# Kernel optimization log

Hardware: AMD Instinct MI355X
Metric: run time of the kernel (lower is better)

## Reference

```python
"""One inference step (DEPTH layers) of a hybrid causal decoder trunk: HGRN2 gated linear
recurrence (state expansion) in parallel with a chunked causal gMLP spatial-gating mixer,
merged by per-channel sigmoid gates, followed by a gated ConvFFN; sandwich RMSNorm on every sub-layer.

Inputs:
  x_prompt       (BATCH, SEQ, D_MODEL)       new sequences, positions 0..SEQ-1
  x_sample       (DEC_BATCH, DEC_SEQ, D_MODEL) new tokens at positions PAST_LEN..PAST_LEN+DEC_SEQ-1
  state_hgrn     (DEPTH, DEC_BATCH, H_A, DK_A, DV_A)   HGRN2 recurrent matrix state after PAST_LEN tokens
  cache_ffn_conv (DEPTH, DEC_BATCH, CONV_W-1, 2*D_FF)  last CONV_W-1 up-projected FFN rows
  weights (stacked over DEPTH; lb_param has DEPTH+1 rows)
Output tuple:
  (y_prompt          (BATCH, SEQ, D_MODEL),
   y_sample          (DEC_BATCH, DEC_SEQ, D_MODEL),
   new_state_hgrn_prompt (DEPTH, BATCH, H_A, DK_A, DV_A),
   new_state_hgrn_sample (DEPTH, DEC_BATCH, H_A, DK_A, DV_A),
   new_conv_prompt   (DEPTH, BATCH, CONV_W-1, 2*D_FF),
   new_conv_sample   (DEPTH, DEC_BATCH, CONV_W-1, 2*D_FF),
   new_gmlp_v_sample (DEPTH, DEC_BATCH, DEC_SEQ, D_B))   normalised v rows of the chunk opened at PAST_LEN
"""
import jax, jax.numpy as jnp
from jax import lax
import numpy as np

D_MODEL = 1024
BATCH = 8
SEQ = 2048
DEPTH = 1
DEC_BATCH = 128
DEC_SEQ = 4

H_A = 8
DK_A = 128
DV_A = 64
D_QA = H_A * DK_A
D_VA = H_A * DV_A
HGRN_CHUNK = 64
H_B = 4
CH_B = 128
D_B = H_B * CH_B
CHUNK = 128
D_FF = 2816
CONV_W = 3
EPS = 1e-6

SIZES = (D_QA, D_QA, D_VA, D_VA, D_B, D_B, D_MODEL, D_MODEL)
D_IN = sum(SIZES)
SPLIT_IDX = tuple(int(s) for s in np.cumsum(SIZES)[:-1])


def rms_norm(x, g):
    xf = x.astype(jnp.float32)
    y = xf * lax.rsqrt(jnp.mean(xf * xf, axis=-1, keepdims=True) + EPS)
    return (y * g.astype(jnp.float32)).astype(x.dtype)


def layer_norm(x, g, b):
    xf = x.astype(jnp.float32)
    mu = jnp.mean(xf, axis=-1, keepdims=True)
    xc = xf - mu
    y = xc * lax.rsqrt(jnp.mean(xc * xc, axis=-1, keepdims=True) + EPS)
    return (y * g.astype(jnp.float32) + b.astype(jnp.float32)).astype(x.dtype)


def hgrn2_chunk(S, q, k, i, logf):
    C = q.shape[-2]
    b = jnp.cumsum(logf, axis=-2)
    causal = jnp.tril(jnp.ones((C, C), dtype=bool))
    diff = b[..., :, None, :] - b[..., None, :, :]
    decay = jnp.exp(jnp.where(causal[:, :, None], diff, -jnp.inf))
    scores = jnp.einsum('bhtk,bhtsk,bhsk->bhts', q, decay, k)
    o = jnp.einsum('bhts,bhsv->bhtv', scores, i) + jnp.einsum('bhtk,bhkv->bhtv', q * jnp.exp(b), S)
    b_last = b[..., -1:, :]
    S_new = jnp.exp(b_last[..., 0, :])[..., None] * S + jnp.einsum('bhsk,bhsv->bhkv', k * jnp.exp(b_last - b), i)
    return S_new, o


def hgrn2_mixer(q, f_logit, i, S0, lb):
    B, L, _ = q.shape
    qf = jax.nn.silu(q.astype(jnp.float32))
    f = lb + (1.0 - lb) * jax.nn.sigmoid(f_logit.astype(jnp.float32))
    logf = jnp.log(f)
    k = 1.0 - f
    heads = lambda t, d: t.reshape(B, L, H_A, d).transpose(0, 2, 1, 3)
    qh, kh, lfh = heads(qf, DK_A), heads(k, DK_A), heads(logf, DK_A)
    ih = heads(i.astype(jnp.float32), DV_A)
    C = HGRN_CHUNK if L % HGRN_CHUNK == 0 else L
    nc = L // C
    to_chunks = lambda t: jnp.moveaxis(t.reshape(B, H_A, nc, C, t.shape[-1]), 2, 0)
    S_fin, o = lax.scan(lambda S, xs: hgrn2_chunk(S, *xs), S0.astype(jnp.float32),
                        (to_chunks(qh), to_chunks(kh), to_chunks(ih), to_chunks(lfh)))
    o = jnp.moveaxis(o, 0, 2).reshape(B, H_A, L, DV_A).transpose(0, 2, 1, 3)
    return o, S_fin


def chunk_spatial_gate(u, vn, w_s, b_s):
    B, L, _ = u.shape
    c = min(L, CHUNK)
    n = L // c
    vg = vn.reshape(B, n, c, H_B, CH_B)
    w = jnp.tril(w_s[:, :c, :c])
    s = jnp.einsum('gts,bnsgc->bntgc', w, vg) + b_s[:, :c].T[None, None, :, :, None]
    return u * s.reshape(B, L, D_B)


def decoder_layer(x, S0, conv_prev, lb, mix_pre_g, w_in, hgrn_norm_g, gmlp_ln_g, gmlp_ln_b, w_s, b_s,
                  w_pa, w_pb, w_o, mix_post_g, ffn_pre_g, w_up, conv_w, conv_b, w_down, ffn_post_g):
    B, L, _ = x.shape
    xn = rms_norm(x, mix_pre_g)
    z = xn @ w_in
    q, f_logit, i, og, u, v, ga, gb = jnp.split(z, SPLIT_IDX, axis=-1)
    oa, S_new = hgrn2_mixer(q, f_logit, i, S0, lb)
    oa = rms_norm(oa.astype(x.dtype), hgrn_norm_g) * jax.nn.silu(og.reshape(B, L, H_A, DV_A))
    oa = oa.reshape(B, L, D_VA)
    vn = layer_norm(jax.nn.gelu(v), gmlp_ln_g, gmlp_ln_b)
    ob = chunk_spatial_gate(jax.nn.gelu(u), vn, w_s, b_s)
    h = jax.nn.sigmoid(ga) * (oa @ w_pa) + jax.nn.sigmoid(gb) * (ob @ w_pb)
    x = x + rms_norm(h @ w_o, mix_post_g)
    xn = rms_norm(x, ffn_pre_g)
    up = xn @ w_up
    hp = jnp.concatenate([conv_prev.astype(up.dtype), up], axis=1)
    conv = conv_b + sum(conv_w[j] * hp[:, j:j + L] for j in range(CONV_W))
    gate, val = jnp.split(conv, 2, axis=-1)
    x = x + rms_norm((jax.nn.gelu(gate) * val) @ w_down, ffn_post_g)
    return x, S_new, hp[:, -(CONV_W - 1):], vn


def setup_inputs(seed: int = 0) -> dict:
    key = jax.random.key(seed)
    ks = jax.random.split(key, 24)
    nrm = lambda k, shape, s: jax.random.normal(k, shape, jnp.float32) * s
    gain = lambda k, shape: 1.0 + 0.05 * jax.random.normal(k, shape, jnp.float32)
    return {
        'x_prompt': nrm(ks[0], (BATCH, SEQ, D_MODEL), 1.0),
        'x_sample': nrm(ks[1], (DEC_BATCH, DEC_SEQ, D_MODEL), 1.0),
        'state_hgrn': nrm(ks[2], (DEPTH, DEC_BATCH, H_A, DK_A, DV_A), 0.5),
        'cache_ffn_conv': nrm(ks[3], (DEPTH, DEC_BATCH, CONV_W - 1, 2 * D_FF), 1.0),
        'lb_param': nrm(ks[4], (DEPTH + 1, D_QA), 0.1),
        'mix_pre_g': gain(ks[5], (DEPTH, D_MODEL)),
        'w_in': nrm(ks[6], (DEPTH, D_MODEL, D_IN), D_MODEL ** -0.5),
        'hgrn_norm_g': gain(ks[7], (DEPTH, DV_A)),
        'gmlp_ln_g': gain(ks[8], (DEPTH, D_B)),
        'gmlp_ln_b': nrm(ks[9], (DEPTH, D_B), 0.02),
        'w_s': nrm(ks[10], (DEPTH, H_B, CHUNK, CHUNK), CHUNK ** -0.5),
        'b_s': 1.0 + nrm(ks[11], (DEPTH, H_B, CHUNK), 0.1),
        'w_pa': nrm(ks[12], (DEPTH, D_VA, D_MODEL), D_VA ** -0.5),
        'w_pb': nrm(ks[13], (DEPTH, D_B, D_MODEL), D_B ** -0.5),
        'w_o': nrm(ks[14], (DEPTH, D_MODEL, D_MODEL), D_MODEL ** -0.5),
        'mix_post_g': gain(ks[15], (DEPTH, D_MODEL)),
        'ffn_pre_g': gain(ks[16], (DEPTH, D_MODEL)),
        'w_up': nrm(ks[17], (DEPTH, D_MODEL, 2 * D_FF), D_MODEL ** -0.5),
        'conv_w': nrm(ks[18], (DEPTH, CONV_W, 2 * D_FF), CONV_W ** -0.5),
        'conv_b': nrm(ks[19], (DEPTH, 2 * D_FF), 0.02),
        'w_down': nrm(ks[20], (DEPTH, D_FF, D_MODEL), D_FF ** -0.5),
        'ffn_post_g': gain(ks[21], (DEPTH, D_MODEL)),
    }


def reference(x_prompt, x_sample, state_hgrn, cache_ffn_conv, lb_param, mix_pre_g, w_in, hgrn_norm_g,
              gmlp_ln_g, gmlp_ln_b, w_s, b_s, w_pa, w_pb, w_o, mix_post_g, ffn_pre_g, w_up, conv_w,
              conv_b, w_down, ffn_post_g):
    lb_all = jnp.cumsum(jax.nn.softmax(lb_param.astype(jnp.float32), axis=0), axis=0)
    yp, ys = x_prompt, x_sample
    sp_l, ss_l, cp_l, cs_l, vs_l = [], [], [], [], []
    S_zero = jnp.zeros((x_prompt.shape[0], H_A, DK_A, DV_A), jnp.float32)
    conv_zero = jnp.zeros((x_prompt.shape[0], CONV_W - 1, 2 * D_FF), x_prompt.dtype)
    for l in range(DEPTH):
        w = (mix_pre_g[l], w_in[l], hgrn_norm_g[l], gmlp_ln_g[l], gmlp_ln_b[l], w_s[l], b_s[l],
             w_pa[l], w_pb[l], w_o[l], mix_post_g[l], ffn_pre_g[l], w_up[l], conv_w[l], conv_b[l],
             w_down[l], ffn_post_g[l])
        yp, sp, cp, _ = decoder_layer(yp, S_zero, conv_zero, lb_all[l], *w)
        ys, ss, cs, vs = decoder_layer(ys, state_hgrn[l], cache_ffn_conv[l], lb_all[l], *w)
        sp_l.append(sp); ss_l.append(ss); cp_l.append(cp); cs_l.append(cs); vs_l.append(vs)
    return (yp, ys, jnp.stack(sp_l), jnp.stack(ss_l), jnp.stack(cp_l), jnp.stack(cs_l), jnp.stack(vs_l))
```

## Files before the change

kernel.hip:

```cpp
#include <hip/hip_runtime.h>
#include <cstdio>
#include <cstdint>
namespace pg8 {
#define PG8_LAS __attribute__((address_space(3)))
typedef unsigned short bf16_t;
typedef short bf16x8 __attribute__((ext_vector_type(8)));
typedef float f32x4 __attribute__((ext_vector_type(4)));
typedef unsigned u32x4 __attribute__((ext_vector_type(4)));
constexpr int BM = 256, BK = 64, HALF = 128, HTB = HALF * BK * 2  , STAGE_BYTES = 8 * HTB, NXCD = 8, WGM = 8;

__host__ __device__ __forceinline__ int lds_byte(int r, int c) { const int st = (r >> 4) * 2 + (c >> 5), rr = r & 15, cc = c & 31, ob = rr * 64 + cc * 2; return st * 1024 + (ob ^ (((ob >> 9) & 1) << 5)); }
__host__ __device__ __forceinline__ void stage_rc(int b, int& R, int& C) { const int st = b / 1024, sb = b % 1024, swz = sb ^ (((sb >> 9) & 1) << 5); R = (st >> 1) * 16 + swz / 64; C = (st & 1) * 32 + (swz % 64) / 2; }
__host__ __device__ __forceinline__ int perm32(int rho) { const int n = rho >> 4, i = rho & 15; return 8 * (i >> 2) + 4 * n + (i & 3); }

struct Unit { int pm, pn, ks; };
struct Gemm { const bf16_t* A; const bf16_t* Bt; int M, N, K, lda, ldb, ksl; };

struct StaticOrder {
    int nM, nN, nwg, G, c;
    __host__ __device__ void init(int M, int N, int G_, int c_) { nM = M / BM; nN = N / BM; nwg = nM * nN; G = G_; c = c_; }
    __host__ __device__ bool next(int i, Unit& u) const {
        const long L = (long)i * G + c; if (L >= nwg) return false;
        int wgid = (int)L; { const int q = nwg / NXCD, r = nwg % NXCD, xcd = wgid % NXCD, off = wgid / NXCD; wgid = (xcd < r ? xcd * (q + 1) : r * (q + 1) + (xcd - r) * q) + off; }
        const int nig = WGM * nN, gid = wgid / nig, fm = gid * WGM, gsz = (nM - fm) < WGM ? (nM - fm) : WGM;
// ... 6 lines not shown
typedef __bf16 bf16x2_t __attribute__((ext_vector_type(2)));
typedef float f32x2_t __attribute__((ext_vector_type(2)));
__device__ __forceinline__ unsigned cvt_pk_bf16(float lo, float hi) { const f32x2_t v = {lo, hi}; const bf16x2_t b = __builtin_convertvector(v, bf16x2_t); return __builtin_bit_cast(unsigned, b); }
typedef float f32x2 __attribute__((ext_vector_type(2)));
__device__ __forceinline__ f32x2 gelu_pk(f32x2 v) {
    const f32x2 av = __builtin_elementwise_abs(v), d = av * 0.2316418882f + 1.0f;
    f32x2 t; t.x = __builtin_amdgcn_rcpf(d.x); t.y = __builtin_amdgcn_rcpf(d.y);
    f32x2 q = t * 0.5307027145f + (-0.7265760135f); q = q * t + 0.7107068705f; q = q * t + (-0.142248368f); q = q * t + 0.127414796f; q = q * t;
    const f32x2 s = (v * v) * (-0.72134752044f);
    f32x2 e; e.x = __builtin_amdgcn_exp2f(s.x); e.y = __builtin_amdgcn_exp2f(s.y);
    const f32x2 m = v * (q * e), r = v - m;
    f32x2 o; o.x = v.x < 0.f ? m.x : r.x; o.y = v.y < 0.f ? m.y : r.y; return o;
}

template <int ACT  > struct EpiBf16 {
    static constexpr bool PERM = true, AFTER_DRAIN = false; static_assert(ACT == 0 || ACT == 1, "EpiBf16: ACT is 0 (none) or 1 (gelu_pk)");
    bf16_t* O; int ldc; const float* bias; int split_cols; size_t split_stride; float scale0;
    __device__ __forceinline__ void operator()(const f32x4 (&acc)[2][2][4][2], const Unit& u, int wr, int wc, int fr, int fq) const {
        const int row0 = u.pm * BM + wr * 64 + fr; int colt = u.pn * BM; bf16_t* base = O;
        float sc = 1.f; if (split_cols) { const int t = colt / split_cols; base += (size_t)t * split_stride; colt -= t * split_cols; if (t == 0) sc = scale0; }
        const int col0 = colt + wc * 32 + 8 * fq, bcol0 = u.pn * BM + wc * 32 + 8 * fq;
        f32x4 bv[2][2];
#pragma unroll
        for (int bj = 0; bj < 2; ++bj)
#pragma unroll
            for (int n = 0; n < 2; ++n) bv[bj][n] = bias ? *(const f32x4*)(bias + bcol0 + bj * HALF + 4 * n) : (f32x4){0.f, 0.f, 0.f, 0.f};
#pragma unroll
        for (int ai = 0; ai < 2; ++ai)
#pragma unroll
            for (int m = 0; m < 4; ++m) { bf16_t* rowp = base + (size_t)(row0 + ai * HALF + m * 16) * ldc + col0;
#pragma unroll
// ... 83 lines not shown
            PG8_LDA(At, 0, 1); PG8_STAGE(PG8_SA(0, 0), a2, voffA);
            PG8_BAR; PG8_WAIT_L(0); PG8_MMA(1, 0, At, B0); PG8_BAR; PG8_SCHED;
            PG8_STAGE(PG8_SB(0, 1), b2 + hstepB, voffB);
            PG8_WAIT_V(6); PG8_BAR; PG8_MMA(1, 1, At, B1); PG8_BAR;
            PG8_LDB(B0, 1, 0); PG8_SCHED; PG8_LDA(At, 1, 0); PG8_STAGE(PG8_SA(0, 1), a2 + hstepA, voffA);
            PG8_WAIT_L(8); PG8_BAR; PG8_WAIT_L(0); PG8_MMA(0, 0, At, B0); PG8_BAR; PG8_SCHED;
            PG8_LDB(B1, 1, 1); PG8_STAGE(PG8_SB(1, 0), b3, voffB);
            PG8_BAR; PG8_WAIT_L(0); PG8_MMA(0, 1, At, B1); PG8_BAR;
            PG8_LDA(At, 1, 1); PG8_STAGE(PG8_SA(1, 0), a3, voffA);
            PG8_BAR; PG8_WAIT_L(0); PG8_MMA(1, 0, At, B0); PG8_BAR; PG8_SCHED;
            PG8_STAGE(PG8_SB(1, 1), b3 + hstepB, voffB);
            PG8_WAIT_V(6); PG8_BAR; PG8_MMA(1, 1, At, B1); PG8_BAR;
            }
        }
        if constexpr (ALIGN_EPI) { if (wr == 0) PG8_BAR; }
        if constexpr (!Epi::AFTER_DRAIN) { E(acc, cur, wr, wc, fr, fq); S.done(cur); }
        if (!has_next) break;
#pragma unroll
        for (int a = 0; a < 2; ++a)
#pragma unroll
            for (int b = 0; b < 2; ++b)
#pragma unroll
                for (int m = 0; m < 4; ++m)
#pragma unroll
                    for (int n = 0; n < 2; ++n) acc[a][b][m][n] = (f32x4){0.f, 0.f, 0.f, 0.f};
        cur = nxt; cA = nA; cB = nB; ++ui;
        if constexpr (ALIGN_EPI) { if (wr == 1) PG8_BAR; }
    }
    PG8_WAIT_V(0);
    if constexpr (!ALIGN_EPI) { if (wr == 0) PG8_BAR; }
    PG8_BAR;
    if constexpr (Epi::AFTER_DRAIN) { E.fused(acc, cur, wr, wc, fr, fq, lds, wid, lane); S.done(cur); }
#undef PG8_SA
#undef PG8_SB
#undef PG8_STAGE
#undef PG8_LDA
#undef PG8_LDB
#undef PG8_MMA
#undef PG8_WAIT_V
#undef PG8_WAIT_L
#undef PG8_BAR
#undef PG8_SCHED
}
struct EpiF32 {
    static constexpr bool PERM = false, AFTER_DRAIN = false;
    float* C; int ldc;
    __device__ __forceinline__ void operator()(const f32x4 (&acc)[2][2][4][2], const Unit& u, int wr, int wc, int fr, int fq) const {
        const int row0 = u.pm * BM + wr * 64 + fr, col0 = u.pn * BM + wc * 32 + 4 * fq;
#pragma unroll
        for (int ai = 0; ai < 2; ++ai)
#pragma unroll
            for (int m = 0; m < 4; ++m) { float* rowp = C + (size_t)(row0 + ai * HALF + m * 16) * ldc + col0;
#pragma unroll
                for (int bj = 0; bj < 2; ++bj)
#pragma unroll
                    for (int n = 0; n < 2; ++n) *(f32x4*)(rowp + bj * HALF + n * 16) = acc[ai][bj][m][n]; }
    }
};
__device__ __forceinline__ float bf_lo(unsigned w) { return __uint_as_float(w << 16); }
__device__ __forceinline__ float bf_hi(unsigned w) { return __uint_as_float(w & 0xffff0000u); }
__device__ __forceinline__ float sigm(float x) { return __builtin_amdgcn_rcpf(1.0f + __builtin_amdgcn_exp2f(-1.4426950408889634f * x)); }
template <int MODE> __device__ __forceinline__ float zact(float x, float lb) {
    if (MODE == 0) return x * sigm(x);
    if (MODE == 1) { const float f = lb + (1.0f - lb) * sigm(x); return 0.6931471805599453f * __builtin_amdgcn_logf(f); }
    if (MODE == 2) return x;
    if (MODE == 3) return x * sigm(1.5957691216057308f * (x + 0.044715f * x * x * x));
    return sigm(x);
}
template <int N> __device__ __forceinline__ float row_shr(float v) {
    return __builtin_bit_cast(float, __builtin_amdgcn_update_dpp(0, __builtin_bit_cast(int, v), 0x110 + N, 0xf, 0xf, true));
}
struct EpiZ {
    static constexpr bool PERM = true, AFTER_DRAIN = false;
    bf16_t* Z; const float* lb; bf16_t* ZX;
    template <int MODE> __device__ __forceinline__ void run(const f32x4 (&acc)[2][2][4][2], const Unit& u, int wr, int wc, int fr, int fq) const {
        const int row0 = u.pm * BM + wr * 64 + fr, col0 = u.pn * BM + wc * 32 + 8 * fq;
        f32x4 lv[2][2];
#pragma unroll
        for (int bj = 0; bj < 2; ++bj)
#pragma unroll
            for (int n = 0; n < 2; ++n) lv[bj][n] = (MODE == 1) ? *(const f32x4*)(lb + (col0 - 1024) + bj * HALF + 4 * n) : (f32x4){0.f, 0.f, 0.f, 0.f};
#pragma unroll
        for (int ai = 0; ai < 2; ++ai)
#pragma unroll
            for (int m = 0; m < 4; ++m) { bf16_t* rowp = Z + (size_t)(row0 + ai * HALF + m * 16) * 6144 + col0;
#pragma unroll
                for (int bj = 0; bj < 2; ++bj) { const f32x4 a = acc[ai][bj][m][0], b = acc[ai][bj][m][1]; const f32x4 l0 = lv[bj][0], l1 = lv[bj][1];
                    u32x4 w; w.x = cvt_pk_bf16(zact<MODE>(a[0], l0[0]), zact<MODE>(a[1], l0[1])); w.y = cvt_pk_bf16(zact<MODE>(a[2], l0[2]), zact<MODE>(a[3], l0[3]));
// ... 34 lines not shown
                        *(u32x2*)(ZX + r * 2048 + 1024 + kc0 + bj * HALF + 4 * n) = (u32x2){wH[m][0], wH[m][1]}; }
                    asm volatile("" ::: "memory");
                }
    }
    __device__ __forceinline__ void operator()(const f32x4 (&acc)[2][2][4][2], const Unit& u, int wr, int wc, int fr, int fq) const {
        const int pn = u.pn;
        if (pn < 4) run<0>(acc, u, wr, wc, fr, fq);
        else if (pn < 8) { if (u.pm < 64) run_hgrn(acc, u, wr, wc, fr, fq); else run<1>(acc, u, wr, wc, fr, fq); }
        else if (pn < 10) run<2>(acc, u, wr, wc, fr, fq);
        else if (pn < 12) run<0>(acc, u, wr, wc, fr, fq);
        else if (pn < 16) run<3>(acc, u, wr, wc, fr, fq);
        else run<4>(acc, u, wr, wc, fr, fq);
    }
};
struct EpiGateF32 {
    static constexpr bool PERM = true, AFTER_DRAIN = false;
    float* C; const bf16_t* Z; int gcol;
    __device__ __forceinline__ void operator()(const f32x4 (&acc)[2][2][4][2], const Unit& u, int wr, int wc, int fr, int fq) const {
        const int row0 = u.pm * BM + wr * 64 + fr, col0 = u.pn * BM + wc * 32 + 8 * fq;
#pragma unroll
        for (int ai = 0; ai < 2; ++ai)
#pragma unroll
            for (int m = 0; m < 4; ++m) { const size_t r = (size_t)(row0 + ai * HALF + m * 16);
#pragma unroll
                for (int bj = 0; bj < 2; ++bj) { const u32x4 gw = *(const u32x4*)(Z + r * 6144 + gcol + col0 + bj * HALF);
                    const f32x4 a = acc[ai][bj][m][0], b = acc[ai][bj][m][1];
                    f32x4 o0, o1; o0[0] = a[0] * bf_lo(gw.x); o0[1] = a[1] * bf_hi(gw.x); o0[2] = a[2] * bf_lo(gw.y); o0[3] = a[3] * bf_hi(gw.y);
                    o1[0] = b[0] * bf_lo(gw.z); o1[1] = b[1] * bf_hi(gw.z); o1[2] = b[2] * bf_lo(gw.w); o1[3] = b[3] * bf_hi(gw.w);
                    float* p = C + r * 1024 + col0 + bj * HALF; *(f32x4*)p = o0; *(f32x4*)(p + 4) = o1; } }
    }
};
struct EpiComb {
    static constexpr bool PERM = true, AFTER_DRAIN = false;
    bf16_t* H; const float* Hf; const bf16_t* Z; int gcol;
    __device__ __forceinline__ void operator()(const f32x4 (&acc)[2][2][4][2], const Unit& u, int wr, int wc, int fr, int fq) const {
        const int row0 = u.pm * BM + wr * 64 + fr, col0 = u.pn * BM + wc * 32 + 8 * fq;
#pragma unroll
        for (int ai = 0; ai < 2; ++ai)
#pragma unroll
            for (int m = 0; m < 4; ++m) { const size_t r = (size_t)(row0 + ai * HALF + m * 16);
#pragma unroll
                for (int bj = 0; bj < 2; ++bj) { const u32x4 gw = *(const u32x4*)(Z + r * 6144 + gcol + col0 + bj * HALF);
                    const float* hp = Hf + r * 1024 + col0 + bj * HALF; const f32x4 h0 = *(const f32x4*)hp, h1 = *(const f32x4*)(hp + 4);
                    const f32x4 a = acc[ai][bj][m][0], b = acc[ai][bj][m][1];
                    u32x4 w; w.x = cvt_pk_bf16(h0[0] + a[0] * bf_lo(gw.x), h0[1] + a[1] * bf_hi(gw.x)); w.y = cvt_pk_bf16(h0[2] + a[2] * bf_lo(gw.y), h0[3] + a[3] * bf_hi(gw.y));
                    w.z = cvt_pk_bf16(h1[0] + b[0] * bf_lo(gw.z), h1[1] + b[1] * bf_hi(gw.z)); w.w = cvt_pk_bf16(h1[2] + b[2] * bf_lo(gw.w), h1[3] + b[3] * bf_hi(gw.w));
                    *(u32x4*)(H + r * 1024 + col0 + bj * HALF) = w; } }
    }
};

struct SampleSplitOrder {
    int KS, c;
    __device__ __forceinline__ bool next(int i, Unit& u) const { if (i > 0 || c >= 8 * KS) return false; u.ks = c % KS; const int t = c / KS; u.pn = t & 3; u.pm = 64 + (t >> 2); return true; }
    __device__ __forceinline__ void a_ready(const Unit&) const {}
    __device__ __forceinline__ void done(const Unit&) const {}
};
struct EpiSlabF32 {
    static constexpr bool PERM = false, AFTER_DRAIN = false;
    float* S;
    __device__ __forceinline__ void operator()(const f32x4 (&acc)[2][2][4][2], const Unit& u, int wr, int wc, int fr, int fq) const {
        const int row0 = (u.pm - 64) * BM + wr * 64 + fr, col0 = u.pn * BM + wc * 32 + 4 * fq; float* base = S + (size_t)u.ks * 512 * 1024;
#pragma unroll
        for (int ai = 0; ai < 2; ++ai)
#pragma unroll
            for (int m = 0; m < 4; ++m) { float* rowp = base + (size_t)(row0 + ai * HALF + m * 16) * 1024 + col0;
#pragma unroll
                for (int bj = 0; bj < 2; ++bj)
#pragma unroll
                    for (int n = 0; n < 2; ++n) *(f32x4*)(rowp + bj * HALF + n * 16) = acc[ai][bj][m][n]; }
    }
};
}
constexpr int NWAVES = 8, NT = 512;
constexpr int MP = 16384, MS = 512, M = MP + MS;
constexpr int D = 1024, DIN = 6144, FF = 2816, FF2 = 5632;
constexpr int ZQ = 0, ZF = 1024, ZI = 2048, ZOG = 2560, ZU = 3072, ZV = 3584, ZGA = 4096, ZGB = 5120;
constexpr float EPS = 1e-6f;
constexpr size_t O_YP = 0, O_YS = 16777216, O_SP = 17301504, O_SS = 17825792, O_CP = 26214400, O_CS = 26304512, O_VS = 27746304, O_END = 28008448;
constexpr size_t MiB = 1u << 20, KiB = 1u << 10;
constexpr size_t WS_CTL = 0, CTL_ZERO_BYTES = 1 * MiB;
constexpr size_t WS_WIN = 1 * MiB, WS_WPA = 13 * MiB, WS_WPB = 14 * MiB, WS_WO = 15 * MiB, WS_WUP = 17 * MiB, WS_WDN = 28 * MiB;
constexpr size_t WS_LB = 33 * MiB + 512 * KiB;
constexpr size_t WS_WSB = 33 * MiB + 576 * KiB;
constexpr size_t WS_XN = 34 * MiB;
constexpr size_t WS_Z = 67 * MiB;
constexpr size_t WS_OA = 265 * MiB, WS_OB = 281 * MiB + 512 * KiB;
constexpr size_t WS_HF = 298 * MiB;
constexpr size_t WS_H = 364 * MiB;
constexpr size_t WS_Y = 67 * MiB;
constexpr size_t WS_UP = 133 * MiB;
constexpr size_t WS_G = 314 * MiB + 512 * KiB;
constexpr size_t WS_SLAB8 = 34 * MiB;
constexpr size_t WS_SLAB4 = 406 * MiB;
constexpr size_t WS_SLABA = 414 * MiB, WS_SLABB = 418 * MiB;
constexpr size_t WS_END = 422 * MiB;
constexpr int CW_CNT = 8192;
constexpr int CW_BAR = 4096;

constexpr int RING_OFF = 0, RING_BYTES = 131072;
constexpr int LDSCTL_OFF = RING_BYTES, MISC_OFF = LDSCTL_OFF + 320;
constexpr int AUX_OFF = RING_BYTES + 1024;
constexpr int LDS_BYTES = 147456;

#define GAS __attribute__((address_space(1)))
#define LAS __attribute__((address_space(3)))
typedef unsigned short bf16;
typedef unsigned v4u __attribute__((ext_vector_type(4)));
typedef unsigned v2u __attribute__((ext_vector_type(2)));
typedef float f32x4 __attribute__((ext_vector_type(4)));
// ... 190 lines not shown
__device__ __forceinline__ void gmlp_sample_item(LAS unsigned char* lds, const bf16* Z, int sb, const float* lng, const float* lnb, const float* ws, const float* bs, bf16* OB, float* vs_out, int tid) {
    LAS float* VN = (LAS float*)lds;
    const int lane = tid & 63, wave = tid >> 6; const int r0 = MP + 4 * sb;
    if (wave < 4) { const int row = wave; const v4u w = *(const GAS v4u*)(Z + (size_t)(r0 + row) * DIN + ZV + 8 * lane);
        float a[8] = {bflo(w.x), bfhi(w.x), bflo(w.y), bfhi(w.y), bflo(w.z), bfhi(w.z), bflo(w.w), bfhi(w.w)};
        const float s = wave_sum(((a[0] + a[1]) + (a[2] + a[3])) + ((a[4] + a[5]) + (a[6] + a[7]))); const float mean = s * (1.f / 512.f); float q = 0.f;
#pragma unroll
        for (int e = 0; e < 8; ++e) { a[e] -= mean; q += a[e] * a[e]; }
        const float rstd = 1.0f / sqrtf(wave_sum(q) * (1.f / 512.f) + EPS);
#pragma unroll
        for (int e = 0; e < 8; ++e) { const float vn = a[e] * rstd * lng[8 * lane + e] + lnb[8 * lane + e]; VN[row * 512 + 8 * lane + e] = vn; vs_out[(size_t)(4 * sb + row) * 512 + 8 * lane + e] = vn; } }
    __syncthreads();
    for (int idx = tid; idx < 4 * 512; idx += NT) { const int t = idx >> 9, c = idx & 511, g = c >> 7; float s = bs[g * 128 + t];
        for (int q = 0; q <= t; ++q) s += ws[(size_t)g * 16384 + t * 128 + q] * VN[q * 512 + c];
        const size_t row = (size_t)(r0 + t); const float gu = bf2f(Z[row * DIN + ZU + c]);
        OB[row * 512 + c] = (bf16)f2bf(gu * s); }
    __syncthreads();
}

__device__ __forceinline__ void conv_gate_item(const bf16* UP, const float* cache, const float* cw, const float* cb, bf16* G, float* cp, float* cs, int rb, int oc) {
    const int j0 = 8 * oc; const int r0 = 16 * rb; const bool sample = r0 >= MP;
    float w0g[8], w1g[8], w2g[8], bg[8], w0v[8], w1v[8], w2v[8], bv[8];
#pragma unroll
    for (int e = 0; e < 8; ++e) { w0g[e] = cw[j0 + e]; w1g[e] = cw[FF2 + j0 + e]; w2g[e] = cw[2 * FF2 + j0 + e]; bg[e] = cb[j0 + e];
        w0v[e] = cw[FF + j0 + e]; w1v[e] = cw[FF2 + FF + j0 + e]; w2v[e] = cw[2 * FF2 + FF + j0 + e]; bv[e] = cb[FF + j0 + e]; }
    float g2[8], g1[8], v2[8], v1[8];
    if (!sample) {
        if ((r0 & 2047) == 0) {
#pragma unroll
            for (int e = 0; e < 8; ++e) { g2[e] = 0.f; g1[e] = 0.f; v2[e] = 0.f; v1[e] = 0.f; }
        } else {
// ... 109 lines not shown
        for (int ks = 0; ks < 2; ++ks) { const bf16x8v a = hc_tr8(Bx + HC_KH0 + (32 * ks + 8 * g + q) * HC_PQ + (16 * kt + 4 * p) * 2, 4 * HC_PQ);
            K.S[kt] = __builtin_amdgcn_mfma_f32_16x16x32_bf16(a, bI[ks], K.S[kt], 0, 0, 0); } }
    float sq[16];
#pragma unroll
    for (int mt = 0; mt < 4; ++mt)
#pragma unroll
        for (int r = 0; r < 4; ++r) { float s = K.O[mt][r] * K.O[mt][r]; s += pg8::row_shr<1>(s); s += pg8::row_shr<2>(s); s += pg8::row_shr<4>(s); s += pg8::row_shr<8>(s); sq[4 * mt + r] = s; }
    if (c == 15) { LAS float* ssq = (LAS float*)(lds + HC_SSQ);
#pragma unroll
        for (int mt = 0; mt < 4; ++mt)
#pragma unroll
            for (int r = 0; r < 4; ++r) ssq[(16 * mt + 4 * g + r) * 4 + w] = sq[4 * mt + r]; }
}
__device__ __forceinline__ void hc_epi(const HcCons& K, LAS unsigned char* lds, int w, int c, int g, int grow0, int h, bf16* OA, float gn) {
    const LAS f32x4* ssq = (const LAS f32x4*)(lds + HC_SSQ); const int vs = 16 * w;
    bf16* oc = OA + (size_t)grow0 * 512 + 64 * h; const unsigned lo = (unsigned)(4 * g) * 512 + vs + c;
#pragma unroll
    for (int mt = 0; mt < 4; ++mt)
#pragma unroll
        for (int r = 0; r < 4; ++r) { const f32x4 p4 = ssq[16 * mt + 4 * g + r]; const float ss = (p4[0] + p4[1]) + (p4[2] + p4[3]);
            const float rn = __builtin_amdgcn_rsqf(ss * (1.f / 64.f) + EPS);
            oc[lo + (unsigned)(16 * mt + r) * 512] = (bf16)f2bf(K.O[mt][r] * rn * gn * K.gs[4 * mt + r]); }
}
__device__ __forceinline__ void hgrn_chunked(LAS unsigned char* lds, const bf16* Z, const bf16* ZX, int b, int h, float* Sout, bf16* OA, const float* ng, int tid) {
    const int lane = tid & 63, wave = __builtin_amdgcn_readfirstlane(tid >> 6);
    const int c = lane & 15, g = lane >> 4, q = (lane & 15) >> 2, p = lane & 3;
    const int rowbase = b * 2048; constexpr int NCH = 32;
    if (wave >= 4) {
        const int ptid = tid - 256, pw = wave - 4;
        HcRegs R;
        hc_load(R, Z, ZX, rowbase, h, ptid);
        hc_write(R, lds, lds, ptid);
        hc_load(R, Z, ZX, rowbase + 64, h, ptid);
        HC_BAR();
        hc_pcomp(lds, lds, pw, c, g);
        HC_BAR();
        for (int ch = 0; ch < NCH; ++ch) {
// ... 36 lines not shown
    for (int t = 0; t < 4; ++t) { const bf16* zr = Z + (size_t)(row0 + t) * DIN;
        Lq[t * 128 + lane] = bf2f(zr[ZQ + 128 * h + lane]); Lq[t * 128 + 64 + lane] = bf2f(zr[ZQ + 128 * h + 64 + lane]);
        Lf[t * 128 + lane] = __expf(bf2f(zr[ZF + 128 * h + lane])); Lf[t * 128 + 64 + lane] = __expf(bf2f(zr[ZF + 128 * h + 64 + lane]));
        iv[t] = bf2f(zr[ZI + 64 * h + lane]); gs[t] = bf2f(zr[ZOG + 64 * h + lane]); }
    LDS_WAIT(); asm volatile("" ::: "memory");
    float o[4] = {0.f, 0.f, 0.f, 0.f};
#pragma unroll
    for (int k4 = 0; k4 < 32; ++k4) {
#pragma unroll
        for (int t = 0; t < 4; ++t) { const f32x4 f4 = *(const LAS f32x4*)(Lf + t * 128 + 4 * k4), q4 = *(const LAS f32x4*)(Lq + t * 128 + 4 * k4);
#pragma unroll
            for (int e = 0; e < 4; ++e) { const float f = f4[e]; S[4 * k4 + e] = f * S[4 * k4 + e] + (1.0f - f) * iv[t]; o[t] += q4[e] * S[4 * k4 + e]; } } }
    const float gn = ng[lane];
#pragma unroll
    for (int t = 0; t < 4; ++t) { const float r = 1.0f / sqrtf(wave_sum(o[t] * o[t]) * (1.f / 64.f) + EPS);
        OA[(size_t)(row0 + t) * 512 + 64 * h + lane] = (bf16)f2bf(o[t] * r * gn * gs[t]); }
#pragma unroll
    for (int k = 0; k < 128; ++k) Sout[(size_t)k * 64 + lane] = S[k];
    LDS_WAIT(); asm volatile("" ::: "memory");
}
constexpr int GM_P = 272, GM_VN = 0, GM_W = 34816;
__device__ __forceinline__ void gmlp_prompt_bng(LAS unsigned char* lds, const bf16* Z, int r0, int g, const float* lng, const float* lnb, const bf16* WSB, const float* bs, bf16* OB, int tid) {
    const int lane = tid & 63, w = __builtin_amdgcn_readfirstlane(tid >> 6);
    const int c = lane & 15, g4 = lane >> 4, q = (lane & 15) >> 2, p = lane & 3;
    const int prow = tid >> 4, pc = tid & 15;
    float mean[4], rstd[4];
    {
        v4u vr[16];
#pragma unroll
        for (int j = 0; j < 16; ++j) vr[j] = *(const GAS v4u*)(Z + (size_t)(r0 + prow + 32 * (j >> 2)) * DIN + ZV + 128 * (j & 3) + 8 * pc);
#pragma unroll
// ... 26 lines not shown
#pragma unroll
    for (int ct = 0; ct < 8; ++ct) gu[ct] = *(const GAS v2u*)(Z + orow * DIN + ZU + 128 * g + 16 * ct + 4 * g4);
    const float bsv = bs[g * 128 + 16 * w + c];
    __syncthreads();
    const int nks = (16 * w + 15) / 32 + 1;
    f32x4 acc[8];
#pragma unroll
    for (int ct = 0; ct < 8; ++ct) acc[ct] = (f32x4){0.f, 0.f, 0.f, 0.f};
    for (int ks = 0; ks < nks; ++ks) {
        const bf16x8v bW = *(const LAS bf16x8v*)(lds + GM_W + (16 * w + c) * GM_P + (32 * ks + 8 * g4) * 2);
#pragma unroll
        for (int ct = 0; ct < 8; ++ct) { const bf16x8v aV = hc_tr8(lds + GM_VN + (32 * ks + 8 * g4 + q) * GM_P + (16 * ct + 4 * p) * 2, 4 * GM_P);
            acc[ct] = __builtin_amdgcn_mfma_f32_16x16x32_bf16(aV, bW, acc[ct], 0, 0, 0); } }
#pragma unroll
    for (int ct = 0; ct < 8; ++ct) { v2u o; o.x = pg8::cvt_pk_bf16(bflo(gu[ct].x) * (acc[ct][0] + bsv), bfhi(gu[ct].x) * (acc[ct][1] + bsv)); o.y = pg8::cvt_pk_bf16(bflo(gu[ct].y) * (acc[ct][2] + bsv), bfhi(gu[ct].y) * (acc[ct][3] + bsv));
        *(GAS v2u*)(OB + orow * 512 + 128 * g + 16 * ct + 4 * g4) = o; }
    __syncthreads();
}
struct Args { const float* in[22]; float* out; unsigned char* ws; };
__global__ void __launch_bounds__(NWAVES * 64, 2) mk_fwd(Args args) {
    extern __shared__ __attribute__((aligned(16))) unsigned char lds[];
    LAS unsigned char* L = (LAS unsigned char*)lds;
    volatile LAS unsigned* MISC = (volatile LAS unsigned*)(L + MISC_OFF);
    const int tid = threadIdx.x, lane = tid & 63, wave = __builtin_amdgcn_readfirstlane(tid >> 6);
    const int G = gridDim.x, bx = blockIdx.x;
    const int vcu = (G % 8 == 0) ? (bx % 8) * (G / 8) + bx / 8 : bx;
    unsigned char* ws = args.ws;
    for (int u = tid; u < (LDS_BYTES - LDSCTL_OFF) / 4; u += NT) ((LAS unsigned*)(L + LDSCTL_OFF))[u] = 0u;
    __syncthreads();
    XcdBarrier bar = xcd_barrier_post((unsigned*)(ws + WS_CTL) + CW_BAR, MISC + 8);

    const float* x_prompt = args.in[0]; const float* x_sample = args.in[1]; const float* state_hgrn = args.in[2]; const float* cache_conv = args.in[3];
    const float* lb_param = args.in[4]; const float* mix_pre_g = args.in[5]; const float* w_in = args.in[6]; const float* hgrn_norm_g = args.in[7];
    const float* gmlp_ln_g = args.in[8]; const float* gmlp_ln_b = args.in[9]; const float* w_s = args.in[10]; const float* b_s = args.in[11];
    const float* w_pa = args.in[12]; const float* w_pb = args.in[13]; const float* w_o = args.in[14]; const float* mix_post_g = args.in[15];
    const float* ffn_pre_g = args.in[16]; const float* w_up = args.in[17]; const float* conv_w = args.in[18]; const float* conv_b = args.in[19];
    const float* w_down = args.in[20]; const float* ffn_post_g = args.in[21];
    float* out = args.out;
    bf16* WinT = (bf16*)(ws + WS_WIN); bf16* WpaT = (bf16*)(ws + WS_WPA); bf16* WpbT = (bf16*)(ws + WS_WPB); bf16* WoT = (bf16*)(ws + WS_WO);
    bf16* WupT = (bf16*)(ws + WS_WUP); bf16* WdnT = (bf16*)(ws + WS_WDN); float* LB = (float*)(ws + WS_LB); bf16* WSB = (bf16*)(ws + WS_WSB);
    bf16* XN = (bf16*)(ws + WS_XN); bf16* Z = (bf16*)(ws + WS_Z); bf16* OA = (bf16*)(ws + WS_OA); bf16* OB = (bf16*)(ws + WS_OB);
    float* HF = (float*)(ws + WS_HF); bf16* H = (bf16*)(ws + WS_H); float* Y = (float*)(ws + WS_Y); bf16* UP = (bf16*)(ws + WS_UP); bf16* GG = (bf16*)(ws + WS_G);
    float* SLAB8 = (float*)(ws + WS_SLAB8); float* SLAB4 = (float*)(ws + WS_SLAB4); float* SLABA = (float*)(ws + WS_SLABA); float* SLABB = (float*)(ws + WS_SLABB);
    bf16* ZX = (bf16*)out;
    int KSUB = 256; asm volatile("" : "+s"(KSUB));
    float* X1 = out;

    {
        LAS float* scr = (LAS float*)(L + RING_OFF + wave * 16384);
        const int gw = vcu * NWAVES + wave, NGW = G * NWAVES;
        constexpr int I_IN = (D / 64) * (DIN / 32), I_PA = (512 / 64) * (D / 32), I_O = (D / 64) * (D / 32), I_UP = (D / 64) * (FF2 / 32), I_DN = (FF / 64) * (D / 32);
        constexpr int NITEMS = I_IN + 2 * I_PA + I_O + I_UP + I_DN;
        for (int it = gw; it < NITEMS; it += NGW) {
            int r = it;
            if (r < I_IN) { p0_transpose_item(w_in, DIN, WinT, D, 0, scr, r, lane); continue; } r -= I_IN;
            if (r < I_PA) { p0_transpose_item(w_pa, D, WpaT, 512, 0, scr, r, lane); continue; } r -= I_PA;
            if (r < I_PA) { p0_transpose_item(w_pb, D, WpbT, 512, 0, scr, r, lane); continue; } r -= I_PA;
            if (r < I_O) { p0_transpose_item(w_o, D, WoT, D, 0, scr, r, lane); continue; } r -= I_O;
            if (r < I_UP) { p0_transpose_item(w_up, FF2, WupT, D, 0, scr, r, lane); continue; } r -= I_UP;
            p0_transpose_item(w_down, D, WdnT, FF, 0, scr, r, lane);
        }
        for (int m = gw; m < M; m += NGW) { const float* xr = (m < MP) ? x_prompt + (size_t)m * D : x_sample + (size_t)(m - MP) * D; rms_row_to_bf16(xr, mix_pre_g, XN + (size_t)m * D, lane); }
        if (bx >= 8 && bx < 24) for (int i = (bx - 8) * 4096 + tid; i < (bx - 7) * 4096; i += NT) { const int t = (i >> 7) & 127, s_ = i & 127; WSB[i] = (bf16)f2bf(s_ <= t ? w_s[i] : 0.f); }
        if (bx == 0) for (int k = tid; k < 1024; k += NT) LB[k] = 1.0f / (1.0f + __expf(lb_param[1024 + k] - lb_param[k]));
    }
    xcd_barrier(bar);

    { pg8::Gemm g{XN, WinT, M, DIN, D, D, D, 0}; pg8::StaticOrder S; S.init(M, DIN, G, bx); pg8::EpiZ E{Z, LB, ZX};
      pg8::gemm_phase<pg8::EpiZ, pg8::StaticOrder, true, true>(L + RING_OFF, g, S, E); }
    xcd_barrier(bar);

    if (bx < 64) {
        const int b = bx >> 3, h = bx & 7;
        hgrn_chunked(L, Z, ZX, b, h, out + O_SP + (size_t)bx * 8192, OA, hgrn_norm_g, tid);
    } else {
        { const int wi = (bx - 64) * NWAVES + wave; if (wi < 1024) { const int sb = wi >> 3, h = wi & 7;
            hgrn_sample_wave(L + wave * 4096, Z, sb, h, state_hgrn + (size_t)wi * 8192, out + O_SS + (size_t)wi * 8192, OA, hgrn_norm_g, lane); } }
        __syncthreads();
        for (int it = bx - 64; it < 512 + 128; it += G - 64) {
            if (it < 512) { const int b = it >> 6, n = (it >> 2) & 15, g = it & 3; gmlp_prompt_bng(L, Z, b * 2048 + n * 128, g, gmlp_ln_g, gmlp_ln_b, WSB, b_s, OB, tid); }
            else gmlp_sample_item(L, Z, it - 512, gmlp_ln_g, gmlp_ln_b, w_s, b_s, OB, out + O_VS, tid);
        }
    }
    xcd_barrier(bar);

    { pg8::Gemm g{OA, WpaT, MP, D, 512, 512, 512, 0}; pg8::StaticOrder S; S.init(MP, D, G, bx); pg8::EpiGateF32 E{HF, Z, ZGA};
      pg8::gemm_phase<pg8::EpiGateF32, pg8::StaticOrder, false, true>(L + RING_OFF, g, S, E); }
    { pg8::Gemm g{OA, WpaT, M, D, KSUB, 512, 512, 512}; pg8::SampleSplitOrder S{2, bx}; pg8::EpiSlabF32 E{SLABA};
      pg8::gemm_phase<pg8::EpiSlabF32, pg8::SampleSplitOrder, false, true>(L + RING_OFF, g, S, E); }
    xcd_barrier(bar);
    { pg8::Gemm g{OB, WpbT, MP, D, 512, 512, 512, 0}; pg8::StaticOrder S; S.init(MP, D, G, bx); pg8::EpiComb E{H, HF, Z, ZGB};
      pg8::gemm_phase<pg8::EpiComb, pg8::StaticOrder, false, true>(L + RING_OFF, g, S, E); }
    { pg8::Gemm g{OB, WpbT, M, D, KSUB, 512, 512, 512}; pg8::SampleSplitOrder S{2, bx}; pg8::EpiSlabF32 E{SLABB};
      pg8::gemm_phase<pg8::EpiSlabF32, pg8::SampleSplitOrder, false, true>(L + RING_OFF, g, S, E); }
    xcd_barrier(bar);
    {
        for (int r = bx * 2 + (wave >> 2); r < bx * 2 + 2; r += 2) { const int cidx = (wave & 3) * 256 + lane * 4; const size_t o = (size_t)r * 1024 + cidx;
            const f32x4 a0 = *(const GAS f32x4*)(SLABA + o), a1 = *(const GAS f32x4*)(SLABA + 512 * 1024 + o), b0 = *(const GAS f32x4*)(SLABB + o), b1 = *(const GAS f32x4*)(SLABB + 512 * 1024 + o);
            const v2u ga = *(const GAS v2u*)(Z + (size_t)(MP + r) * DIN + ZGA + cidx), gb = *(const GAS v2u*)(Z + (size_t)(MP + r) * DIN + ZGB + cidx);
            v2u hw; hw.x = pk2(bflo(ga.x) * (a0[0] + a1[0]) + bflo(gb.x) * (b0[0] + b1[0]), bfhi(ga.x) * (a0[1] + a1[1]) + bfhi(gb.x) * (b0[1] + b1[1]));
            hw.y = pk2(bflo(ga.y) * (a0[2] + a1[2]) + bflo(gb.y) * (b0[2] + b1[2]), bfhi(ga.y) * (a0[3] + a1[3]) + bfhi(gb.y) * (b0[3] + b1[3]));
            *(GAS v2u*)(H + (size_t)(MP + r) * D + cidx) = hw; }
        publish_count((unsigned*)(ws + WS_CTL) + CW_CNT);
    }
    { pg8::Gemm g{H, WoT, MP, D, D, D, D, 0}; pg8::StaticOrder S; S.init(MP, D, G, bx); pg8::EpiF32 E{Y, D};
      pg8::gemm_phase<pg8::EpiF32, pg8::StaticOrder, false, true>(L + RING_OFF, g, S, E); }
    wait_count((unsigned*)(ws + WS_CTL) + CW_CNT, (unsigned)G, (unsigned*)(ws + WS_CTL) + CW_BAR + XB_TMO);
    { pg8::Gemm g{H, WoT, M, D, KSUB, D, D, 512}; pg8::SampleSplitOrder S{4, bx}; pg8::EpiSlabF32 E{SLAB4};
      pg8::gemm_phase<pg8::EpiSlabF32, pg8::SampleSplitOrder, false, true>(L + RING_OFF, g, S, E); }
    xcd_barrier(bar);
    {
        const int gw = bx * NWAVES + wave, NGW = G * NWAVES;
        for (int m = gw; m < M; m += NGW) {
// ... 67 lines not shown
```

Baseline: 1.098 ms.

## Merge the two gMLP projection GEMMs into one paired-K GEMM with mid-accumulator rescale

OA and OB become interleaved halves of a single row buffer with a 1024 stride, and the Wpa/Wpb transposes are packed into one concatenated weight. The prompt path now runs one GEMM whose two K-halves are consecutive units. Between the halves the accumulator is scaled by ga/gb, and after the second half it is multiplied by gb, which computes ga*A + gb*B without the float HF intermediate or a grid barrier. The sample path uses a 4-way split into one slab. This removes an f32 HF round trip and one xcd_barrier, but it relies on division by gb clamped at 1e-30, which risks precision loss or overflow when gates are tiny.

```diff
diff --git a/kernel.hip b/kernel.hip
--- a/kernel.hip
+++ b/kernel.hip
@@ -44,7 +44,7 @@
 }
 
 template <int ACT  > struct EpiBf16 {
-    static constexpr bool PERM = true, AFTER_DRAIN = false; static_assert(ACT == 0 || ACT == 1, "EpiBf16: ACT is 0 (none) or 1 (gelu_pk)");
+    static constexpr bool PERM = true, AFTER_DRAIN = false, HAS_MID = false; static_assert(ACT == 0 || ACT == 1, "EpiBf16: ACT is 0 (none) or 1 (gelu_pk)");
     bf16_t* O; int ldc; const float* bias; int split_cols; size_t split_stride; float scale0;
     __device__ __forceinline__ void operator()(const f32x4 (&acc)[2][2][4][2], const Unit& u, int wr, int wc, int fr, int fq) const {
         const int row0 = u.pm * BM + wr * 64 + fr; int colt = u.pn * BM; bf16_t* base = O;
@@ -158,8 +158,9 @@
             }
         }
         if constexpr (ALIGN_EPI) { if (wr == 0) PG8_BAR; }
-        if constexpr (!Epi::AFTER_DRAIN) { E(acc, cur, wr, wc, fr, fq); S.done(cur); }
+        if constexpr (!Epi::AFTER_DRAIN) { if constexpr (Epi::HAS_MID) E.run(acc, cur, wr, wc, fr, fq); else E(acc, cur, wr, wc, fr, fq); S.done(cur); }
         if (!has_next) break;
+        if (!Epi::HAS_MID || nxt.ks == 0) {
 #pragma unroll
         for (int a = 0; a < 2; ++a)
 #pragma unroll
@@ -168,6 +169,7 @@
                 for (int m = 0; m < 4; ++m)
 #pragma unroll
                     for (int n = 0; n < 2; ++n) acc[a][b][m][n] = (f32x4){0.f, 0.f, 0.f, 0.f};
+        }
         cur = nxt; cA = nA; cB = nB; ++ui;
         if constexpr (ALIGN_EPI) { if (wr == 1) PG8_BAR; }
     }
@@ -187,7 +189,7 @@
 #undef PG8_SCHED
 }
 struct EpiF32 {
-    static constexpr bool PERM = false, AFTER_DRAIN = false;
+    static constexpr bool PERM = false, AFTER_DRAIN = false, HAS_MID = false;
     float* C; int ldc;
     __device__ __forceinline__ void operator()(const f32x4 (&acc)[2][2][4][2], const Unit& u, int wr, int wc, int fr, int fq) const {
         const int row0 = u.pm * BM + wr * 64 + fr, col0 = u.pn * BM + wc * 32 + 4 * fq;
@@ -215,7 +217,7 @@
     return __builtin_bit_cast(float, __builtin_amdgcn_update_dpp(0, __builtin_bit_cast(int, v), 0x110 + N, 0xf, 0xf, true));
 }
 struct EpiZ {
-    static constexpr bool PERM = true, AFTER_DRAIN = false;
+    static constexpr bool PERM = true, AFTER_DRAIN = false, HAS_MID = false;
     bf16_t* Z; const float* lb; bf16_t* ZX;
     template <int MODE> __device__ __forceinline__ void run(const f32x4 (&acc)[2][2][4][2], const Unit& u, int wr, int wc, int fr, int fq) const {
         const int row0 = u.pm * BM + wr * 64 + fr, col0 = u.pn * BM + wc * 32 + 8 * fq;
@@ -280,7 +282,7 @@
     }
 };
 struct EpiGateF32 {
-    static constexpr bool PERM = true, AFTER_DRAIN = false;
+    static constexpr bool PERM = true, AFTER_DRAIN = false, HAS_MID = false;
     float* C; const bf16_t* Z; int gcol;
     __device__ __forceinline__ void operator()(const f32x4 (&acc)[2][2][4][2], const Unit& u, int wr, int wc, int fr, int fq) const {
         const int row0 = u.pm * BM + wr * 64 + fr, col0 = u.pn * BM + wc * 32 + 8 * fq;
@@ -297,7 +299,7 @@
     }
 };
 struct EpiComb {
-    static constexpr bool PERM = true, AFTER_DRAIN = false;
+    static constexpr bool PERM = true, AFTER_DRAIN = false, HAS_MID = false;
     bf16_t* H; const float* Hf; const bf16_t* Z; int gcol;
     __device__ __forceinline__ void operator()(const f32x4 (&acc)[2][2][4][2], const Unit& u, int wr, int wc, int fr, int fq) const {
         const int row0 = u.pm * BM + wr * 64 + fr, col0 = u.pn * BM + wc * 32 + 8 * fq;
@@ -315,6 +317,46 @@
     }
 };
 
+struct EpiP3 {
+    static constexpr bool PERM = true, AFTER_DRAIN = false, HAS_MID = true;
+    bf16_t* H; const bf16_t* Z; int gacol, gbcol;
+    __device__ __forceinline__ void mid(f32x4 (&acc)[2][2][4][2], const Unit& u, int wr, int wc, int fr, int fq) const {
+        const int row0 = u.pm * BM + wr * 64 + fr, col0 = u.pn * BM + wc * 32 + 8 * fq;
+#pragma unroll
+        for (int ai = 0; ai < 2; ++ai)
+#pragma unroll
+            for (int m = 0; m < 4; ++m) { const bf16_t* zr = Z + (size_t)(row0 + ai * HALF + m * 16) * 6144 + col0;
+#pragma unroll
+                for (int bj = 0; bj < 2; ++bj) { const u32x4 ga = *(const u32x4*)(zr + gacol + bj * HALF), gb = *(const u32x4*)(zr + gbcol + bj * HALF);
+                    f32x4 r0, r1;
+                    r0[0] = bf_lo(ga.x) * __builtin_amdgcn_rcpf(fmaxf(bf_lo(gb.x), 1e-30f)); r0[1] = bf_hi(ga.x) * __builtin_amdgcn_rcpf(fmaxf(bf_hi(gb.x), 1e-30f));
+                    r0[2] = bf_lo(ga.y) * __builtin_amdgcn_rcpf(fmaxf(bf_lo(gb.y), 1e-30f)); r0[3] = bf_hi(ga.y) * __builtin_amdgcn_rcpf(fmaxf(bf_hi(gb.y), 1e-30f));
+                    r1[0] = bf_lo(ga.z) * __builtin_amdgcn_rcpf(fmaxf(bf_lo(gb.z), 1e-30f)); r1[1] = bf_hi(ga.z) * __builtin_amdgcn_rcpf(fmaxf(bf_hi(gb.z), 1e-30f));
+                    r1[2] = bf_lo(ga.w) * __builtin_amdgcn_rcpf(fmaxf(bf_lo(gb.w), 1e-30f)); r1[3] = bf_hi(ga.w) * __builtin_amdgcn_rcpf(fmaxf(bf_hi(gb.w), 1e-30f));
+                    acc[ai][bj][m][0] = acc[ai][bj][m][0] * r0; acc[ai][bj][m][1] = acc[ai][bj][m][1] * r1; }
+                asm volatile("" ::: "memory"); }
+    }
+    __device__ __forceinline__ void run(f32x4 (&acc)[2][2][4][2], const Unit& u, int wr, int wc, int fr, int fq) const { if (u.ks == 0) mid(acc, u, wr, wc, fr, fq); else fin(acc, u, wr, wc, fr, fq); }
+    __device__ __forceinline__ void fin(const f32x4 (&acc)[2][2][4][2], const Unit& u, int wr, int wc, int fr, int fq) const {
+        const int row0 = u.pm * BM + wr * 64 + fr, col0 = u.pn * BM + wc * 32 + 8 * fq;
+#pragma unroll
+        for (int ai = 0; ai < 2; ++ai)
+#pragma unroll
+            for (int m = 0; m < 4; ++m) { const size_t r = (size_t)(row0 + ai * HALF + m * 16);
+#pragma unroll
+                for (int bj = 0; bj < 2; ++bj) { const u32x4 gw = *(const u32x4*)(Z + r * 6144 + gbcol + col0 + bj * HALF);
+                    const f32x4 a = acc[ai][bj][m][0], b = acc[ai][bj][m][1];
+                    u32x4 w; w.x = cvt_pk_bf16(a[0] * bf_lo(gw.x), a[1] * bf_hi(gw.x)); w.y = cvt_pk_bf16(a[2] * bf_lo(gw.y), a[3] * bf_hi(gw.y));
+                    w.z = cvt_pk_bf16(b[0] * bf_lo(gw.z), b[1] * bf_hi(gw.z)); w.w = cvt_pk_bf16(b[2] * bf_lo(gw.w), b[3] * bf_hi(gw.w));
+                    *(u32x4*)(H + r * 1024 + col0 + bj * HALF) = w; } }
+    }
+};
+struct PairKOrder {
+    StaticOrder base;
+    __device__ __forceinline__ bool next(int i, Unit& u) const { if (!base.next(i >> 1, u)) return false; u.ks = i & 1; return true; }
+    __device__ __forceinline__ void a_ready(const Unit&) const {}
+    __device__ __forceinline__ void done(const Unit&) const {}
+};
 struct SampleSplitOrder {
     int KS, c;
     __device__ __forceinline__ bool next(int i, Unit& u) const { if (i > 0 || c >= 8 * KS) return false; u.ks = c % KS; const int t = c / KS; u.pn = t & 3; u.pm = 64 + (t >> 2); return true; }
@@ -322,7 +364,7 @@
     __device__ __forceinline__ void done(const Unit&) const {}
 };
 struct EpiSlabF32 {
-    static constexpr bool PERM = false, AFTER_DRAIN = false;
+    static constexpr bool PERM = false, AFTER_DRAIN = false, HAS_MID = false;
     float* S;
     __device__ __forceinline__ void operator()(const f32x4 (&acc)[2][2][4][2], const Unit& u, int wr, int wc, int fr, int fq) const {
         const int row0 = (u.pm - 64) * BM + wr * 64 + fr, col0 = u.pn * BM + wc * 32 + 4 * fq; float* base = S + (size_t)u.ks * 512 * 1024;
@@ -342,6 +384,7 @@
 constexpr int D = 1024, DIN = 6144, FF = 2816, FF2 = 5632;
 constexpr int ZQ = 0, ZF = 1024, ZI = 2048, ZOG = 2560, ZU = 3072, ZV = 3584, ZGA = 4096, ZGB = 5120;
 constexpr float EPS = 1e-6f;
+constexpr int LDO = 1024;
 constexpr size_t O_YP = 0, O_YS = 16777216, O_SP = 17301504, O_SS = 17825792, O_CP = 26214400, O_CS = 26304512, O_VS = 27746304, O_END = 28008448;
 constexpr size_t MiB = 1u << 20, KiB = 1u << 10;
 constexpr size_t WS_CTL = 0, CTL_ZERO_BYTES = 1 * MiB;
@@ -350,7 +393,7 @@
 constexpr size_t WS_WSB = 33 * MiB + 576 * KiB;
 constexpr size_t WS_XN = 34 * MiB;
 constexpr size_t WS_Z = 67 * MiB;
-constexpr size_t WS_OA = 265 * MiB, WS_OB = 281 * MiB + 512 * KiB;
+constexpr size_t WS_OA = 265 * MiB;
 constexpr size_t WS_HF = 298 * MiB;
 constexpr size_t WS_H = 364 * MiB;
 constexpr size_t WS_Y = 67 * MiB;
@@ -358,7 +401,7 @@
 constexpr size_t WS_G = 314 * MiB + 512 * KiB;
 constexpr size_t WS_SLAB8 = 34 * MiB;
 constexpr size_t WS_SLAB4 = 406 * MiB;
-constexpr size_t WS_SLABA = 414 * MiB, WS_SLABB = 418 * MiB;
+constexpr size_t WS_SLABP = 414 * MiB;
 constexpr size_t WS_END = 422 * MiB;
 constexpr int CW_CNT = 8192;
 constexpr int CW_BAR = 4096;
@@ -579,7 +622,7 @@
     for (int idx = tid; idx < 4 * 512; idx += NT) { const int t = idx >> 9, c = idx & 511, g = c >> 7; float s = bs[g * 128 + t];
         for (int q = 0; q <= t; ++q) s += ws[(size_t)g * 16384 + t * 128 + q] * VN[q * 512 + c];
         const size_t row = (size_t)(r0 + t); const float gu = bf2f(Z[row * DIN + ZU + c]);
-        OB[row * 512 + c] = (bf16)f2bf(gu * s); }
+        OB[row * LDO + c] = (bf16)f2bf(gu * s); }
     __syncthreads();
 }
 
@@ -719,13 +762,13 @@
 }
 __device__ __forceinline__ void hc_epi(const HcCons& K, LAS unsigned char* lds, int w, int c, int g, int grow0, int h, bf16* OA, float gn) {
     const LAS f32x4* ssq = (const LAS f32x4*)(lds + HC_SSQ); const int vs = 16 * w;
-    bf16* oc = OA + (size_t)grow0 * 512 + 64 * h; const unsigned lo = (unsigned)(4 * g) * 512 + vs + c;
+    bf16* oc = OA + (size_t)grow0 * LDO + 64 * h; const unsigned lo = (unsigned)(4 * g) * LDO + vs + c;
 #pragma unroll
     for (int mt = 0; mt < 4; ++mt)
 #pragma unroll
         for (int r = 0; r < 4; ++r) { const f32x4 p4 = ssq[16 * mt + 4 * g + r]; const float ss = (p4[0] + p4[1]) + (p4[2] + p4[3]);
             const float rn = __builtin_amdgcn_rsqf(ss * (1.f / 64.f) + EPS);
-            oc[lo + (unsigned)(16 * mt + r) * 512] = (bf16)f2bf(K.O[mt][r] * rn * gn * K.gs[4 * mt + r]); }
+            oc[lo + (unsigned)(16 * mt + r) * LDO] = (bf16)f2bf(K.O[mt][r] * rn * gn * K.gs[4 * mt + r]); }
 }
 __device__ __forceinline__ void hgrn_chunked(LAS unsigned char* lds, const bf16* Z, const bf16* ZX, int b, int h, float* Sout, bf16* OA, const float* ng, int tid) {
     const int lane = tid & 63, wave = __builtin_amdgcn_readfirstlane(tid >> 6);
@@ -792,7 +835,7 @@
     const float gn = ng[lane];
 #pragma unroll
     for (int t = 0; t < 4; ++t) { const float r = 1.0f / sqrtf(wave_sum(o[t] * o[t]) * (1.f / 64.f) + EPS);
-        OA[(size_t)(row0 + t) * 512 + 64 * h + lane] = (bf16)f2bf(o[t] * r * gn * gs[t]); }
+        OA[(size_t)(row0 + t) * LDO + 64 * h + lane] = (bf16)f2bf(o[t] * r * gn * gs[t]); }
 #pragma unroll
     for (int k = 0; k < 128; ++k) Sout[(size_t)k * 64 + lane] = S[k];
     LDS_WAIT(); asm volatile("" ::: "memory");
@@ -849,7 +892,7 @@
             acc[ct] = __builtin_amdgcn_mfma_f32_16x16x32_bf16(aV, bW, acc[ct], 0, 0, 0); } }
 #pragma unroll
     for (int ct = 0; ct < 8; ++ct) { v2u o; o.x = pg8::cvt_pk_bf16(bflo(gu[ct].x) * (acc[ct][0] + bsv), bfhi(gu[ct].x) * (acc[ct][1] + bsv)); o.y = pg8::cvt_pk_bf16(bflo(gu[ct].y) * (acc[ct][2] + bsv), bfhi(gu[ct].y) * (acc[ct][3] + bsv));
-        *(GAS v2u*)(OB + orow * 512 + 128 * g + 16 * ct + 4 * g4) = o; }
+        *(GAS v2u*)(OB + orow * LDO + 128 * g + 16 * ct + 4 * g4) = o; }
     __syncthreads();
 }
 struct Args { const float* in[22]; float* out; unsigned char* ws; };
@@ -874,9 +917,9 @@
     float* out = args.out;
     bf16* WinT = (bf16*)(ws + WS_WIN); bf16* WpaT = (bf16*)(ws + WS_WPA); bf16* WpbT = (bf16*)(ws + WS_WPB); bf16* WoT = (bf16*)(ws + WS_WO);
     bf16* WupT = (bf16*)(ws + WS_WUP); bf16* WdnT = (bf16*)(ws + WS_WDN); float* LB = (float*)(ws + WS_LB); bf16* WSB = (bf16*)(ws + WS_WSB);
-    bf16* XN = (bf16*)(ws + WS_XN); bf16* Z = (bf16*)(ws + WS_Z); bf16* OA = (bf16*)(ws + WS_OA); bf16* OB = (bf16*)(ws + WS_OB);
+    bf16* XN = (bf16*)(ws + WS_XN); bf16* Z = (bf16*)(ws + WS_Z); bf16* OA = (bf16*)(ws + WS_OA); bf16* OB = OA + 512;
     float* HF = (float*)(ws + WS_HF); bf16* H = (bf16*)(ws + WS_H); float* Y = (float*)(ws + WS_Y); bf16* UP = (bf16*)(ws + WS_UP); bf16* GG = (bf16*)(ws + WS_G);
-    float* SLAB8 = (float*)(ws + WS_SLAB8); float* SLAB4 = (float*)(ws + WS_SLAB4); float* SLABA = (float*)(ws + WS_SLABA); float* SLABB = (float*)(ws + WS_SLABB);
+    float* SLAB8 = (float*)(ws + WS_SLAB8); float* SLAB4 = (float*)(ws + WS_SLAB4); float* SLABP = (float*)(ws + WS_SLABP);
     bf16* ZX = (bf16*)out;
     int KSUB = 256; asm volatile("" : "+s"(KSUB));
     float* X1 = out;
@@ -889,8 +932,8 @@
         for (int it = gw; it < NITEMS; it += NGW) {
             int r = it;
             if (r < I_IN) { p0_transpose_item(w_in, DIN, WinT, D, 0, scr, r, lane); continue; } r -= I_IN;
-            if (r < I_PA) { p0_transpose_item(w_pa, D, WpaT, 512, 0, scr, r, lane); continue; } r -= I_PA;
-            if (r < I_PA) { p0_transpose_item(w_pb, D, WpbT, 512, 0, scr, r, lane); continue; } r -= I_PA;
+            if (r < I_PA) { p0_transpose_item(w_pa, D, WpaT, D, 0, scr, r, lane); continue; } r -= I_PA;
+            if (r < I_PA) { p0_transpose_item(w_pb, D, WpaT, D, 512, scr, r, lane); continue; } r -= I_PA;
             if (r < I_O) { p0_transpose_item(w_o, D, WoT, D, 0, scr, r, lane); continue; } r -= I_O;
             if (r < I_UP) { p0_transpose_item(w_up, FF2, WupT, D, 0, scr, r, lane); continue; } r -= I_UP;
             p0_transpose_item(w_down, D, WdnT, FF, 0, scr, r, lane);
@@ -919,19 +962,14 @@
     }
     xcd_barrier(bar);
 
-    { pg8::Gemm g{OA, WpaT, MP, D, 512, 512, 512, 0}; pg8::StaticOrder S; S.init(MP, D, G, bx); pg8::EpiGateF32 E{HF, Z, ZGA};
-      pg8::gemm_phase<pg8::EpiGateF32, pg8::StaticOrder, false, true>(L + RING_OFF, g, S, E); }
-    { pg8::Gemm g{OA, WpaT, M, D, KSUB, 512, 512, 512}; pg8::SampleSplitOrder S{2, bx}; pg8::EpiSlabF32 E{SLABA};
-      pg8::gemm_phase<pg8::EpiSlabF32, pg8::SampleSplitOrder, false, true>(L + RING_OFF, g, S, E); }
-    xcd_barrier(bar);
-    { pg8::Gemm g{OB, WpbT, MP, D, 512, 512, 512, 0}; pg8::StaticOrder S; S.init(MP, D, G, bx); pg8::EpiComb E{H, HF, Z, ZGB};
-      pg8::gemm_phase<pg8::EpiComb, pg8::StaticOrder, false, true>(L + RING_OFF, g, S, E); }
-    { pg8::Gemm g{OB, WpbT, M, D, KSUB, 512, 512, 512}; pg8::SampleSplitOrder S{2, bx}; pg8::EpiSlabF32 E{SLABB};
+    { pg8::Gemm g{OA, WpaT, MP, D, 512, D, D, 1024}; pg8::PairKOrder S; S.base.init(MP, D, G, bx); pg8::EpiP3 E{H, Z, ZGA, ZGB};
+      pg8::gemm_phase<pg8::EpiP3, pg8::PairKOrder, false, true>(L + RING_OFF, g, S, E); }
+    { pg8::Gemm g{OA, WpaT, M, D, KSUB, D, D, 512}; pg8::SampleSplitOrder S{4, bx}; pg8::EpiSlabF32 E{SLABP};
       pg8::gemm_phase<pg8::EpiSlabF32, pg8::SampleSplitOrder, false, true>(L + RING_OFF, g, S, E); }
     xcd_barrier(bar);
     {
         for (int r = bx * 2 + (wave >> 2); r < bx * 2 + 2; r += 2) { const int cidx = (wave & 3) * 256 + lane * 4; const size_t o = (size_t)r * 1024 + cidx;
-            const f32x4 a0 = *(const GAS f32x4*)(SLABA + o), a1 = *(const GAS f32x4*)(SLABA + 512 * 1024 + o), b0 = *(const GAS f32x4*)(SLABB + o), b1 = *(const GAS f32x4*)(SLABB + 512 * 1024 + o);
+            const f32x4 a0 = *(const GAS f32x4*)(SLABP + o), a1 = *(const GAS f32x4*)(SLABP + 512 * 1024 + o), b0 = *(const GAS f32x4*)(SLABP + 2 * 512 * 1024 + o), b1 = *(const GAS f32x4*)(SLABP + 3 * 512 * 1024 + o);
             const v2u ga = *(const GAS v2u*)(Z + (size_t)(MP + r) * DIN + ZGA + cidx), gb = *(const GAS v2u*)(Z + (size_t)(MP + r) * DIN + ZGB + cidx);
             v2u hw; hw.x = pk2(bflo(ga.x) * (a0[0] + a1[0]) + bflo(gb.x) * (b0[0] + b1[0]), bfhi(ga.x) * (a0[1] + a1[1]) + bfhi(gb.x) * (b0[1] + b1[1]));
             hw.y = pk2(bflo(ga.y) * (a0[2] + a1[2]) + bflo(gb.y) * (b0[2] + b1[2]), bfhi(ga.y) * (a0[3] + a1[3]) + bfhi(gb.y) * (b0[3] + b1[3]));
```

Result: faster. 1.047 ms (-4.6%).
